# Performance work log

Hardware: AMD Instinct MI355X
Metric: run time of the kernel (lower is better)

The kernel has to match this reference:

```python
import jax, jax.numpy as jnp
from jax import lax

D_MODEL = 1024
BATCH = 4
SEQ = 8192
DEPTH = 2

HEAD_DIM = 64
ROT_DIM = HEAD_DIM // 4
ROPE_THETA = 500000.0
QBLK = 128

DILATED_GROUPS = ((128, 1), (512, 4), (2048, 16))
A_HEADS_PER_GROUP = 2
A_HEADS = A_HEADS_PER_GROUP * len(DILATED_GROUPS)
B_HEADS = 4
IDX_HEADS = 4
IDX_DIM = 64
DSA_TOPK = 256
C_HEADS = 4
D_HEADS = 4

N_BRANCH = 4
D_FF = 2816
LN_EPS = 1e-5
DEEPNORM_ALPHA = (2 * DEPTH) ** 0.25
DEEPNORM_BETA = (8 * DEPTH) ** -0.25

A_QKV_W = 3 * A_HEADS * HEAD_DIM
B_QKV_W = 3 * B_HEADS * HEAD_DIM
IDX_Q_W = IDX_HEADS * IDX_DIM
IDX_K_W = IDX_DIM
IDX_W_W = IDX_HEADS
C_QKV_W = 3 * C_HEADS * HEAD_DIM
D_QKV_W = 3 * D_HEADS * HEAD_DIM
FG_W = D_HEADS
GATE_W = N_BRANCH * D_MODEL
OFF_B = A_QKV_W
OFF_IQ = OFF_B + B_QKV_W
OFF_IK = OFF_IQ + IDX_Q_W
OFF_IW = OFF_IK + IDX_K_W
OFF_C = OFF_IW + IDX_W_W
OFF_D = OFF_C + C_QKV_W
OFF_FG = OFF_D + D_QKV_W
OFF_GATE = OFF_FG + FG_W
SPLIT_POINTS = [OFF_B, OFF_IQ, OFF_IK, OFF_IW, OFF_C, OFF_D, OFF_FG, OFF_GATE]

BRANCH_WIDTHS = (A_HEADS_PER_GROUP * HEAD_DIM, B_HEADS * HEAD_DIM, C_HEADS * HEAD_DIM, D_HEADS * HEAD_DIM)
BRANCH_OFFSETS = (0, BRANCH_WIDTHS[0], BRANCH_WIDTHS[0] + BRANCH_WIDTHS[1],
                  BRANCH_WIDTHS[0] + BRANCH_WIDTHS[1] + BRANCH_WIDTHS[2],
                  BRANCH_WIDTHS[0] + BRANCH_WIDTHS[1] + BRANCH_WIDTHS[2] + BRANCH_WIDTHS[3])


F32 = jnp.float32


def _layer_norm(x, g, b):
    xf = x.astype(F32)
    mu = jnp.mean(xf, axis=-1, keepdims=True)
    var = jnp.mean(jnp.square(xf - mu), axis=-1, keepdims=True)
    return ((xf - mu) * lax.rsqrt(var + LN_EPS) * g.astype(F32) + b.astype(F32)).astype(x.dtype)


def _modulate(h, shift, scale):
    return h * (1 + scale[:, None, :]) + shift[:, None, :]


def _swiglu(u, w_in, w_out):
    g, up = jnp.split(u @ w_in, 2, axis=-1)
    return (jax.nn.silu(g) * up) @ w_out


def _rope_partial(x, pos):
    half = ROT_DIM // 2
    inv_freq = ROPE_THETA ** (-(jnp.arange(half, dtype=F32) * (2.0 / ROT_DIM)))
    ang = pos.astype(F32)[:, None] * inv_freq[None, :]
    cos = jnp.cos(ang)[:, None, :]
    sin = jnp.sin(ang)[:, None, :]
    xr = x[..., :ROT_DIM].astype(F32)
    x1, x2 = xr[..., :half], xr[..., half:]
    rot = jnp.concatenate([x1 * cos - x2 * sin, x2 * cos + x1 * sin], axis=-1)
    return jnp.concatenate([rot.astype(x.dtype), x[..., ROT_DIM:]], axis=-1)


def _to_blocks(a):
    b, t = a.shape[:2]
    return a.reshape(b, t // QBLK, QBLK, *a.shape[2:]).swapaxes(0, 1)


def _from_blocks(a):
    nb, b, q = a.shape[:3]
    return a.swapaxes(0, 1).reshape(b, nb * q, *a.shape[3:])


def _dilated_window_attention(q, k, v, window, dilation):
    bsz, t, h, dh = q.shape
    span = window // dilation
    unit = dilation * span
    t_pad = -(-t // unit) * unit
    nb = t_pad // unit

    def prep(a):
        a = jnp.pad(a, ((0, 0), (0, t_pad - t), (0, 0), (0, 0)))
        a = a.reshape(bsz, t_pad // dilation, dilation, h, dh).transpose(0, 2, 3, 1, 4)
        return a.reshape(bsz, dilation, h, nb, span, dh)

    def with_prev(a):
        prev = jnp.pad(a, ((0, 0), (0, 0), (0, 0), (1, 0), (0, 0), (0, 0)))[:, :, :, :-1]
        return jnp.concatenate([prev, a], axis=4)

    qb = prep(q)
    kk = with_prev(prep(k))
    vv = with_prev(prep(v))
    s = jnp.einsum('brhnqe,brhnke->brhnqk', qb, kk, preferred_element_type=F32) * (dh ** -0.5)
    qi = jnp.arange(span)[:, None]
    kj = jnp.arange(2 * span)[None, :]
    dist = span + qi - kj
    band = (dist >= 0) & (dist <= span)
    before_start = (jnp.arange(nb) == 0)[:, None, None] & (kj < span)[None]
    mask = band[None] & ~before_start
    s = jnp.where(mask, s, -jnp.inf)
    lse = jax.nn.logsumexp(s, axis=-1)
    p = jnp.exp(s - lse[..., None])
    o = jnp.einsum('brhnqk,brhnke->brhnqe', p.astype(v.dtype), vv)
    o = o.reshape(bsz, dilation, h, t_pad // dilation, dh).transpose(0, 3, 1, 2, 4).reshape(bsz, t_pad, h, dh)[:, :t]
    lse = lse.reshape(bsz, dilation, h, t_pad // dilation).transpose(0, 3, 1, 2).reshape(bsz, t_pad, h)[:, :t]
    return o, lse


def _dsa_attention(q, k, v, q_idx, k_idx, w_idx):
    bsz, t, h, dh = q.shape
    topk = min(DSA_TOPK, t // 4)
    key_pos = jnp.arange(t)
    gather = jax.vmap(lambda arr, idx: arr[idx])

    def one_block(args):
        qb, qib, wb, t0 = args
        qpos = t0 + jnp.arange(QBLK)
        rel = jnp.maximum(jnp.einsum('bqhe,bse->bqhs', qib, k_idx, preferred_element_type=F32), 0.0)
        score = jnp.einsum('bqh,bqhs->bqs', wb.astype(F32), rel)
        causal = key_pos[None, :] <= qpos[:, None]
        score = jnp.where(causal[None], score, -jnp.inf)
        _, sel = lax.top_k(score, topk)
        valid = sel <= qpos[None, :, None]
        k_sel = gather(k, sel)
        v_sel = gather(v, sel)
        s = jnp.einsum('bqhe,bqkhe->bhqk', qb, k_sel, preferred_element_type=F32) * (dh ** -0.5)
        s = jnp.where(valid[:, None], s, -jnp.inf)
        p = jax.nn.softmax(s, axis=-1)
        return jnp.einsum('bhqk,bqkhe->bqhe', p.astype(v.dtype), v_sel)

    t0s = jnp.arange(t // QBLK) * QBLK
    out = lax.map(one_block, (_to_blocks(q), _to_blocks(q_idx), _to_blocks(w_idx), t0s))
    return _from_blocks(out)


def _stick_breaking_attention(q, k, v):
    bsz, t, h, dh = q.shape
    key_pos = jnp.arange(t)

    def one_block(args):
        qb, t0 = args
        qpos = t0 + jnp.arange(QBLK)
        z = jnp.einsum('bqhe,bshe->bhqs', qb, k, preferred_element_type=F32) * (dh ** -0.5)
        before = key_pos[None, :] < qpos[:, None]
        log_beta = jax.nn.log_sigmoid(z)
        log_keep = jnp.where(before, jax.nn.log_sigmoid(-z), 0.0)
        later = lax.cumsum(log_keep, axis=3, reverse=True) - log_keep
        a = jnp.where(before, jnp.exp(log_beta + later), 0.0)
        return jnp.einsum('bhqs,bshe->bqhe', a.astype(v.dtype), v)

    t0s = jnp.arange(t // QBLK) * QBLK
    return _from_blocks(lax.map(one_block, (_to_blocks(q), t0s)))


def _forgetting_attention(q, k, v, log_f):
    bsz, t, h, dh = q.shape
    cum = lax.cumsum(log_f, axis=1)
    cum_keys = cum.transpose(0, 2, 1)
    key_pos = jnp.arange(t)

    def one_block(args):
        qb, cq, t0 = args
        qpos = t0 + jnp.arange(QBLK)
        s = jnp.einsum('bqhe,bshe->bhqs', qb, k, preferred_element_type=F32) * (dh ** -0.5)
        s = s + cq.transpose(0, 2, 1)[..., None] - cum_keys[:, :, None, :]
        causal = key_pos[None, :] <= qpos[:, None]
        s = jnp.where(causal, s, -jnp.inf)
        p = jax.nn.softmax(s, axis=-1)
        return jnp.einsum('bhqs,bshe->bqhe', p.astype(v.dtype), v)

    t0s = jnp.arange(t // QBLK) * QBLK
    return _from_blocks(lax.map(one_block, (_to_blocks(q), _to_blocks(cum), t0s)))


def _hybrid_mixer(u, w_in, b_gate, b_forget, w_branch, w_out):
    bsz, t, _ = u.shape
    pos = jnp.arange(t)
    proj = u @ w_in
    a_qkv, b_qkv, i_q, i_k, i_w, c_qkv, d_qkv, f_logit, g_logit = jnp.split(proj, SPLIT_POINTS, axis=-1)

    def qkv(a, h):
        a = a.reshape(bsz, t, 3, h, HEAD_DIM)
        return a[:, :, 0], a[:, :, 1], a[:, :, 2]

    qa, ka, va = qkv(a_qkv, A_HEADS)
    qa, ka = _rope_partial(qa, pos), _rope_partial(ka, pos)
    outs, lses = [], []
    for g, (window, dilation) in enumerate(DILATED_GROUPS):
        hs = slice(g * A_HEADS_PER_GROUP, (g + 1) * A_HEADS_PER_GROUP)
        o, l = _dilated_window_attention(qa[:, :, hs], ka[:, :, hs], va[:, :, hs], window, dilation)
        outs.append(o)
        lses.append(l)
    wts = jax.nn.softmax(jnp.stack(lses), axis=0)
    y_a = jnp.sum(wts[..., None].astype(va.dtype) * jnp.stack(outs), axis=0).reshape(bsz, t, -1)

    qb, kb, vb = qkv(b_qkv, B_HEADS)
    qb, kb = _rope_partial(qb, pos), _rope_partial(kb, pos)
    q_idx = _rope_partial(i_q.reshape(bsz, t, IDX_HEADS, IDX_DIM), pos)
    k_idx = _rope_partial(i_k[:, :, None, :], pos)[:, :, 0]
    y_b = _dsa_attention(qb, kb, vb, q_idx, k_idx, i_w).reshape(bsz, t, -1)

    qc, kc, vc = qkv(c_qkv, C_HEADS)
    y_c = _stick_breaking_attention(qc, kc, vc).reshape(bsz, t, -1)

    qd, kd, vd = qkv(d_qkv, D_HEADS)
    log_f = jax.nn.log_sigmoid((f_logit + b_forget).astype(F32))
    y_d = _forgetting_attention(qd, kd, vd, log_f).reshape(bsz, t, -1)

    gates = jax.nn.sigmoid((g_logit + b_gate).astype(F32)).astype(u.dtype).reshape(bsz, t, N_BRANCH, D_MODEL)
    branches = (y_a, y_b, y_c, y_d)
    merged = gates[:, :, 0] * (y_a @ w_branch[BRANCH_OFFSETS[0]:BRANCH_OFFSETS[1]])
    for i in range(1, N_BRANCH):
        merged = merged + gates[:, :, i] * (branches[i] @ w_branch[BRANCH_OFFSETS[i]:BRANCH_OFFSETS[i + 1]])
    return merged @ w_out


def setup_inputs(seed: int = 0) -> dict:
    key = jax.random.key(seed)
    ks = jax.random.split(key, 16)
    D = D_MODEL

    def normal(k, shape, std):
        return jax.random.normal(k, shape, F32) * std

    std = D ** -0.5
    x = normal(ks[0], (BATCH, SEQ, D), 1.0)
    c = normal(ks[1], (BATCH, D), 1.0)
    ada_w = normal(ks[2], (DEPTH, D, 9 * D), 0.1 * std)
    ada_b = normal(ks[3], (DEPTH, 9 * D), 0.02)
    ln_g = 1.0 + normal(ks[4], (DEPTH, 3, D), 0.02)
    ln_b = normal(ks[5], (DEPTH, 3, D), 0.02)
    ffn_w_in = normal(ks[6], (DEPTH, 2, D, 2 * D_FF), std)
    ffn_w_out = normal(ks[7], (DEPTH, 2, D_FF, D), (D_FF ** -0.5) * DEEPNORM_BETA)

    pk = jax.random.split(ks[8], 13)

    def qkv_cols(k1, k2, h):
        return [normal(k1, (DEPTH, D, 2 * h * HEAD_DIM), std),
                normal(k2, (DEPTH, D, h * HEAD_DIM), std * DEEPNORM_BETA)]

    pieces = (qkv_cols(pk[0], pk[1], A_HEADS)
              + qkv_cols(pk[2], pk[3], B_HEADS)
              + [normal(pk[4], (DEPTH, D, IDX_Q_W), std),
                 normal(pk[5], (DEPTH, D, IDX_K_W), std),
                 normal(pk[6], (DEPTH, D, IDX_W_W), std)]
              + qkv_cols(pk[7], pk[8], C_HEADS)
              + qkv_cols(pk[9], pk[10], D_HEADS)
              + [normal(pk[11], (DEPTH, D, FG_W), std),
                 normal(pk[12], (DEPTH, D, GATE_W), std)])
    mix_w_in = jnp.concatenate(pieces, axis=-1)
    mix_b_gate = normal(ks[9], (DEPTH, GATE_W), 0.02)
    mix_b_forget = jax.random.uniform(ks[10], (DEPTH, D_HEADS), F32, 1.0, 4.0)
    bk = jax.random.split(ks[11], N_BRANCH)
    mix_w_branch = jnp.concatenate(
# ... rest of the reference not shown
```

## Files before the change

kernel.hip:

```cpp
#include <hip/hip_runtime.h>
#include <hip/hip_cooperative_groups.h>
#include <cstdio>
#include <cstdint>
namespace cg = cooperative_groups;

#define REP_TOPK 1
#define REP_AC 1
#define REP_FLASH 1
#define REP_MERGE 1
constexpr int NTHR = 512, NWV = 8;
constexpr int DM = 1024, SEQ = 8192, NTOK = 4 * 8192, DFF = 2816;
constexpr int NPROJ = 3840;
constexpr int PA = 0, PB = 1152, PIQ = 1920, PIK = 2176, PC = 2240, PD = 3008, PIW = 3776;
constexpr float ALPHA = 1.41421356237f;
constexpr size_t W_FIN0 = 0, W_FIN1 = 5767168, W_FOUT0 = 11534336, W_FOUT1 = 11534336 + 2883584, W_IN = 17301504,
                 W_GATE = 21233664, W_BR = 25427968, W_OUT = 26345472, WL_ELEMS = 27394048;
constexpr int LDS_BYTES = 144 * 1024;


typedef unsigned short bf16_t;
typedef short bf16x8 __attribute__((ext_vector_type(8)));
typedef float f32x4 __attribute__((ext_vector_type(4)));

struct Params {
    const float *x, *c, *ada_w, *ada_b, *ln_g, *ln_b, *ffn_w_in, *ffn_w_out, *mix_w_in, *mix_b_gate, *mix_b_forget, *mix_w_branch, *mix_w_out;
    float* out;
    bf16_t* wts; float* mod; float* rope; bf16_t* ubuf; bf16_t* act; bf16_t* proj; bf16_t* merged;
    float* iw; float* logf; float* cum; unsigned* maskb; bf16_t* ybuf;
    unsigned* bar;
};

__device__ __forceinline__ bf16_t f2bf(float f) { unsigned u = __float_as_uint(f); u += 0x7FFFu + ((u >> 16) & 1u); return (bf16_t)(u >> 16); }
__device__ __forceinline__ float bf2f(bf16_t h) { return __uint_as_float(((unsigned)h) << 16); }
__device__ __forceinline__ float blo(unsigned u) { return __uint_as_float(u << 16); }
__device__ __forceinline__ float bhi(unsigned u) { return __uint_as_float(u & 0xffff0000u); }
__device__ __forceinline__ int otid() { int t = threadIdx.x; asm volatile("" : "+v"(t)); return t; }
__device__ __forceinline__ float log_sigmoid(float x) { return fminf(x, 0.f) - log1pf(expf(-fabsf(x))); }

__device__ __forceinline__ int colmap(int mode, int n) {
    if (mode == 0) return n;
    if (mode == 1) { int q = n >> 8, r = n & 255; return r < 128 ? 128 * q + r : 2816 + 128 * q + (r - 128); }
    if (mode == 2) { if (n < 2240) return n; if (n < 3776) return n + 4; if (n < 3780) return 2240 + (n - 3776); if (n < 3784) return n; return -1; }
    return 3784 + n;
}
__device__ __forceinline__ void convert_job(const float* __restrict__ src, int K, int Nsrc, bf16_t* __restrict__ dst, int Ndst, int mode, char* smem) {
    float (*t)[33] = (float (*)[33])smem;
    const int tid = threadIdx.x, tx = tid & 31, ty = tid >> 5;
    const int kt_n = K / 64, ntiles = kt_n * (Ndst / 32);
    for (int tile = blockIdx.x; tile < ntiles; tile += gridDim.x) {
        const int k0 = (tile % kt_n) * 64, n0 = (tile / kt_n) * 32;
        const int sc = colmap(mode, n0 + tx);
        __syncthreads();
#pragma unroll
        for (int i = 0; i < 4; ++i) { const int k = ty + 16 * i; t[k][tx] = sc >= 0 ? src[(size_t)(k0 + k) * Nsrc + sc] : 0.f; }
        __syncthreads();
        const int kk = tid & 63, nb = tid >> 6;
#pragma unroll
        for (int i = 0; i < 4; ++i) { const int n = nb + 8 * i; dst[(size_t)(n0 + n) * K + k0 + kk] = f2bf(t[kk][n]); }
    }
}

__device__ __forceinline__ void phase_prologue(const Params& p, char* smem) {
    for (int l = 0; l < 2; ++l) {
        bf16_t* w = p.wts + (size_t)l * WL_ELEMS;
        convert_job(p.ffn_w_in + (size_t)(l * 2 + 0) * 1024 * 5632, 1024, 5632, w + W_FIN0, 5632, 1, smem);
        convert_job(p.ffn_w_in + (size_t)(l * 2 + 1) * 1024 * 5632, 1024, 5632, w + W_FIN1, 5632, 1, smem);
        convert_job(p.ffn_w_out + (size_t)(l * 2 + 0) * 2816 * 1024, 2816, 1024, w + W_FOUT0, 1024, 0, smem);
        convert_job(p.ffn_w_out + (size_t)(l * 2 + 1) * 2816 * 1024, 2816, 1024, w + W_FOUT1, 1024, 0, smem);
        convert_job(p.mix_w_in + (size_t)l * 1024 * 7880, 1024, 7880, w + W_IN, 3840, 2, smem);
        convert_job(p.mix_w_in + (size_t)l * 1024 * 7880, 1024, 7880, w + W_GATE, 4096, 3, smem);
        convert_job(p.mix_w_branch + (size_t)l * 896 * 1024, 896, 1024, w + W_BR, 1024, 0, smem);
        convert_job(p.mix_w_out + (size_t)l * 1024 * 1024, 1024, 1024, w + W_OUT, 1024, 0, smem);
    }
    for (int idx = blockIdx.x * NTHR + threadIdx.x; idx < SEQ * 8; idx += gridDim.x * NTHR) {
        const int t = idx >> 3, i = idx & 7;
        const float invf = powf(500000.0f, -(float)i * 0.125f);
        const float ang = (float)t * invf;
        p.rope[idx * 2 + 0] = cosf(ang);
        p.rope[idx * 2 + 1] = sinf(ang);
    }
    __syncthreads();
    float* scs = (float*)smem;
    float* red = scs + 4096;
    for (int i = threadIdx.x; i < 4096; i += NTHR) { const float v = p.c[i]; scs[i] = v / (1.f + expf(-v)); }
    __syncthreads();
    const int tid = threadIdx.x, cl = tid & 63, kq = tid >> 6;
    for (int item = blockIdx.x; item < 288; item += gridDim.x) {
        const int l = item / 144, col = (item % 144) * 64 + cl;
        float a0 = 0.f, a1 = 0.f, a2 = 0.f, a3 = 0.f;
// ... 158 lines not shown
    for (int c = 0; c < 4; ++c) { const uint4 v = r[c];
        a = fmaf(q[c * 8 + 0], blo(v.x), a); a = fmaf(q[c * 8 + 1], bhi(v.x), a); a = fmaf(q[c * 8 + 2], blo(v.y), a); a = fmaf(q[c * 8 + 3], bhi(v.y), a);
        a = fmaf(q[c * 8 + 4], blo(v.z), a); a = fmaf(q[c * 8 + 5], bhi(v.z), a); a = fmaf(q[c * 8 + 6], blo(v.w), a); a = fmaf(q[c * 8 + 7], bhi(v.w), a); }
    return a + __shfl_xor(a, 1);
}
__device__ __forceinline__ void axpy32(float (&o)[32], float sc, float pw, const bf16_t* row) {
    const uint4* r = (const uint4*)row;
#pragma unroll
    for (int c = 0; c < 4; ++c) { const uint4 v = r[c];
        o[c * 8 + 0] = fmaf(pw, blo(v.x), o[c * 8 + 0] * sc); o[c * 8 + 1] = fmaf(pw, bhi(v.x), o[c * 8 + 1] * sc);
        o[c * 8 + 2] = fmaf(pw, blo(v.y), o[c * 8 + 2] * sc); o[c * 8 + 3] = fmaf(pw, bhi(v.y), o[c * 8 + 3] * sc);
        o[c * 8 + 4] = fmaf(pw, blo(v.z), o[c * 8 + 4] * sc); o[c * 8 + 5] = fmaf(pw, bhi(v.z), o[c * 8 + 5] * sc);
        o[c * 8 + 6] = fmaf(pw, blo(v.w), o[c * 8 + 6] * sc); o[c * 8 + 7] = fmaf(pw, bhi(v.w), o[c * 8 + 7] * sc); }
}
__device__ __forceinline__ void store_row32(bf16_t* dst, const float (&o)[32], float sc) {
    uint4* r = (uint4*)dst;
#pragma unroll
    for (int c = 0; c < 4; ++c) { uint4 v;
        v.x = (unsigned)f2bf(o[c * 8 + 0] * sc) | ((unsigned)f2bf(o[c * 8 + 1] * sc) << 16); v.y = (unsigned)f2bf(o[c * 8 + 2] * sc) | ((unsigned)f2bf(o[c * 8 + 3] * sc) << 16);
        v.z = (unsigned)f2bf(o[c * 8 + 4] * sc) | ((unsigned)f2bf(o[c * 8 + 5] * sc) << 16); v.w = (unsigned)f2bf(o[c * 8 + 6] * sc) | ((unsigned)f2bf(o[c * 8 + 7] * sc) << 16);
        r[c] = v; }
}
__device__ __forceinline__ void zero32(float (&o)[32]) {
#pragma unroll
    for (int i = 0; i < 32; ++i) o[i] = 0.f;
}

typedef float f32x16 __attribute__((ext_vector_type(16)));
typedef short s16x4 __attribute__((ext_vector_type(4)));
constexpr int FK_PITCH = 72, FV_PITCH = 68;
__device__ __forceinline__ int crow16(int i, int hh) { return (i & 3) + 8 * (i >> 2) + 4 * hh; }
template <int KIND>
__device__ __forceinline__ void flash_unit(const Params& p, int b, int h, int qb, char* smem, int tid) {
    bf16_t* Ks = (bf16_t*)smem;
    bf16_t* Vt = Ks + 2 * 64 * FK_PITCH;
    float* ckl = (float*)(Vt + 2 * 64 * FV_PITCH);
    const int lane = tid & 63, w = tid >> 6, r = lane & 31, hh = lane >> 5;
    const int QOFF = KIND == 0 ? PD : (KIND == 1 ? PB : PC), YOFF = KIND == 0 ? 640 : (KIND == 1 ? 128 : 384);
    const int q0 = qb * 256, qw0 = q0 + 32 * w, tq = qw0 + r;
    const size_t tokb = (size_t)b * SEQ, tok = tokb + tq;
    const float L2E = 1.44269504089f, C1 = 0.125f * 1.44269504089f;
    bf16x8 qf[4];
#pragma unroll
    for (int ks = 0; ks < 4; ++ks) qf[ks] = *(const bf16x8*)(p.proj + tok * NPROJ + QOFF + h * 64 + 16 * ks + 8 * hh);
    float cql = 0.f; if (KIND == 0) cql = p.cum[tok * 4 + h] * L2E;
    const unsigned* mrow = p.maskb + tok * 256;
    f32x16 o0, o1;
#pragma unroll
    for (int i = 0; i < 16; ++i) { o0[i] = 0.f; o1[i] = 0.f; }
    float mrun = -INFINITY, lrun = 0.f;
    const int ntiles = 4 * (qb + 1);
    const int skey = tid >> 3, sch = tid & 7;
    const bf16_t* kg = p.proj + (tokb + skey) * NPROJ + QOFF + 256 + h * 64 + sch * 8;
    const int jfirst = KIND == 2 ? ntiles - 1 : 0;
    uint4 kreg = *(const uint4*)(kg + (size_t)jfirst * 64 * NPROJ), vreg = *(const uint4*)(kg + (size_t)jfirst * 64 * NPROJ + 256);
    float creg = 0.f; if (KIND == 0 && tid < 64) creg = p.cum[(tokb + tid) * 4 + h] * L2E;
    uint2 mreg = make_uint2(0u, 0u); if (KIND == 1) mreg = *(const uint2*)(mrow);
    float run = 0.f;
#pragma unroll 1
    for (int jj = 0; jj < ntiles; ++jj) {
        const int j = KIND == 2 ? ntiles - 1 - jj : jj;
        const int buf = jj & 1;
        bf16_t* ksb = Ks + buf * 64 * FK_PITCH; bf16_t* vtb = Vt + buf * 64 * FV_PITCH; float* cb = ckl + buf * 64;
        *(uint4*)&ksb[skey * FK_PITCH + sch * 8] = kreg;
        {
            bf16_t* vd = vtb + (sch * 8) * FV_PITCH + skey;
            vd[0 * FV_PITCH] = (bf16_t)(vreg.x & 0xffffu); vd[1 * FV_PITCH] = (bf16_t)(vreg.x >> 16);
            vd[2 * FV_PITCH] = (bf16_t)(vreg.y & 0xffffu); vd[3 * FV_PITCH] = (bf16_t)(vreg.y >> 16);
            vd[4 * FV_PITCH] = (bf16_t)(vreg.z & 0xffffu); vd[5 * FV_PITCH] = (bf16_t)(vreg.z >> 16);
            vd[6 * FV_PITCH] = (bf16_t)(vreg.w & 0xffffu); vd[7 * FV_PITCH] = (bf16_t)(vreg.w >> 16);
        }
        if (KIND == 0 && tid < 64) cb[tid] = creg;
        const uint2 mw = mreg;
        if (KIND == 2) { if (__syncthreads_and(run < -60.f)) break; }
        else __syncthreads();
        if (jj + 1 < ntiles) {
            const int jn = KIND == 2 ? j - 1 : j + 1;
            const bf16_t* kn = kg + (size_t)jn * 64 * NPROJ;
            kreg = *(const uint4*)kn; vreg = *(const uint4*)(kn + 256);
            if (KIND == 0 && tid < 64) creg = p.cum[(tokb + jn * 64 + tid) * 4 + h] * L2E;
            if (KIND == 1) mreg = *(const uint2*)(mrow + 2 * jn);
        }
#pragma unroll
        for (int sb = 0; sb < 2; ++sb) {
            const int sub = KIND == 2 ? 1 - sb : sb;
            const int kb = 64 * j + 32 * sub;
            if (KIND == 2 ? (kb > qw0) : (kb > qw0 + 31)) continue;
            f32x16 x;
#pragma unroll
            for (int i = 0; i < 16; ++i) x[i] = 0.f;
#pragma unroll
            for (int ks = 0; ks < 4; ++ks) {
                const bf16x8 a = *(const bf16x8*)&ksb[(32 * sub + r) * FK_PITCH + 16 * ks + 8 * hh];
                x = __builtin_amdgcn_mfma_f32_32x32x16_bf16(a, qf[ks], x, 0, 0, 0);
            }
            if (KIND == 2) {
                const bool diag = (kb == qw0);
                float lk[16], sg[4];
#pragma unroll
                for (int g = 0; g < 4; ++g) {
                    float acc = 0.f;
#pragma unroll
                    for (int e = 0; e < 4; ++e) {
                        const float z = x[4 * g + e] * 0.125f;
                        float lb = fminf(z, 0.f) - 0.69314718056f * __builtin_amdgcn_logf(1.f + __builtin_amdgcn_exp2f(-fabsf(z) * L2E));
                        float l1 = lb - z;
                        if (diag && (kb + 8 * g + 4 * hh + e >= tq)) { lb = -INFINITY; l1 = 0.f; }
                        x[4 * g + e] = lb; lk[4 * g + e] = l1; acc += l1;
                    }
                    sg[g] = acc;
                }
                float sp[4];
#pragma unroll
                for (int g = 0; g < 4; ++g) sp[g] = __shfl_xor(sg[g], 32);
                float after = 0.f;
#pragma unroll
                for (int g = 3; g >= 0; --g) {
                    const float aft = run + after + (hh == 0 ? sp[g] : 0.f);
                    float suf = 0.f;
#pragma unroll
                    for (int e = 3; e >= 0; --e) { const float lb = x[4 * g + e]; x[4 * g + e] = __builtin_amdgcn_exp2f((lb + aft + suf) * L2E); suf += lk[4 * g + e]; }
                    after += sg[g] + sp[g];
                }
                run += after;
            }
            float mt = -INFINITY;
            if (KIND == 0) {
                const bool diag = kb + 31 > qw0;
#pragma unroll
                for (int g = 0; g < 4; ++g) {
                    const f32x4 ck = *(const f32x4*)&cb[32 * sub + 8 * g + 4 * hh];
#pragma unroll
                    for (int e = 0; e < 4; ++e) {
                        float s = fmaf(x[4 * g + e], C1, cql - ck[e]);
                        if (diag && (kb + 8 * g + 4 * hh + e > tq)) s = -INFINITY;
                        x[4 * g + e] = s; mt = fmaxf(mt, s);
                    }
                }
            } else if (KIND == 1) {
                const unsigned wbits = sub == 0 ? mw.x : mw.y;
#pragma unroll
                for (int i = 0; i < 16; ++i) {
                    float s = x[i] * C1;
                    if (!((wbits >> crow16(i, hh)) & 1u)) s = -INFINITY;
                    x[i] = s; mt = fmaxf(mt, s);
                }
            }
            if (KIND != 2) {
            mt = fmaxf(mt, __shfl_xor(mt, 32));
            const float mnew = fmaxf(mrun, mt), msafe = (mnew == -INFINITY) ? 0.f : mnew;
            const float alpha = __builtin_amdgcn_exp2f(mrun - msafe);
            float ps = 0.f;
#pragma unroll
            for (int i = 0; i < 16; ++i) { const float e = __builtin_amdgcn_exp2f(x[i] - msafe); x[i] = e; ps += e; }
            lrun = lrun * alpha + ps; mrun = mnew;
#pragma unroll
            for (int i = 0; i < 16; ++i) { o0[i] *= alpha; o1[i] *= alpha; }
            }
            bf16x8 pf[2];
#pragma unroll
            for (int s = 0; s < 2; ++s) {
                unsigned pk[4];
#pragma unroll
                for (int e = 0; e < 4; ++e) pk[e] = (unsigned)f2bf(x[8 * s + 2 * e]) | ((unsigned)f2bf(x[8 * s + 2 * e + 1]) << 16);
                pf[s] = __builtin_bit_cast(bf16x8, (uint4){pk[0], pk[1], pk[2], pk[3]});
            }
#pragma unroll
            for (int s = 0; s < 2; ++s) {
#pragma unroll
                for (int dt = 0; dt < 2; ++dt) {
                    const bf16_t* vp = vtb + (32 * dt + r) * FV_PITCH + 32 * sub + 16 * s + 4 * hh;
                    const s16x4 lo = *(const s16x4*)vp, hi = *(const s16x4*)(vp + 8);
                    const bf16x8 vf = __builtin_shufflevector(lo, hi, 0, 1, 2, 3, 4, 5, 6, 7);
                    if (dt == 0) o0 = __builtin_amdgcn_mfma_f32_32x32x16_bf16(vf, pf[s], o0, 0, 0, 0);
                    else o1 = __builtin_amdgcn_mfma_f32_32x32x16_bf16(vf, pf[s], o1, 0, 0, 0);
                }
            }
        }
    }
    const float ltot = lrun + __shfl_xor(lrun, 32), inv = KIND == 2 ? 1.f : 1.f / ltot;
    bf16_t* yo = p.ybuf + tok * 896 + YOFF + h * 64;
#pragma unroll
    for (int g = 0; g < 4; ++g) {
        uint2 w0, w1;
        w0.x = (unsigned)f2bf(o0[4 * g] * inv) | ((unsigned)f2bf(o0[4 * g + 1] * inv) << 16); w0.y = (unsigned)f2bf(o0[4 * g + 2] * inv) | ((unsigned)f2bf(o0[4 * g + 3] * inv) << 16);
        w1.x = (unsigned)f2bf(o1[4 * g] * inv) | ((unsigned)f2bf(o1[4 * g + 1] * inv) << 16); w1.y = (unsigned)f2bf(o1[4 * g + 2] * inv) | ((unsigned)f2bf(o1[4 * g + 3] * inv) << 16);
        *(uint2*)(yo + 8 * g + 4 * hh) = w0; *(uint2*)(yo + 32 + 8 * g + 4 * hh) = w1;
    }
}
__device__ __forceinline__ void phase_attn_a(const Params& p, char* smem) {
    const int tid = otid(), lane = tid & 63, w = tid >> 6, r = lane & 31, hh = lane >> 5;
    bf16_t* vt = (bf16_t*)smem + w * (64 * 36);
    const float C1 = 0.125f * 1.44269504089f;
    __syncthreads();
    for (int item = blockIdx.x * NWV + w; item < 2048; item += gridDim.x * NWV) {
        const int hp = item & 1, rho = (item >> 1) & 15, m = (item >> 5) & 15, b = item >> 9;
        const size_t tokb = (size_t)b * SEQ;
        const int tq = 512 * m + rho + 16 * r;
        f32x16 o0, o1;
#pragma unroll
        for (int i = 0; i < 16; ++i) { o0[i] = 0.f; o1[i] = 0.f; }
        float mrun = -INFINITY, lrun = 0.f;
#pragma unroll 1
        for (int g = 0; g < 3; ++g) {
            const int d = g == 0 ? 1 : (g == 1 ? 4 : 16), c = 16 / d, head = 2 * g + hp, nsub = g == 0 ? 20 : (g == 1 ? 8 : 5);
            const int res = rho & (d - 1), n0 = (512 * m + rho - res) / d, nq = n0 + c * r, nmax = n0 + 31 * c, ks0 = n0 - 128;
            bf16x8 qf[4];
#pragma unroll
            for (int ks = 0; ks < 4; ++ks) qf[ks] = *(const bf16x8*)(p.proj + (tokb + tq) * NPROJ + PA + head * 64 + 16 * ks + 8 * hh);
            const bf16_t* kcol = p.proj + tokb * NPROJ + PA + 384 + head * 64;
#pragma unroll 1
            for (int st = 0; st < nsub; ++st) {
                const int kbase = ks0 + 32 * st;
                if (kbase + 31 < 0) continue;
                int kk = kbase + r; kk = kk < 0 ? 0 : (kk > nmax ? nmax : kk);
                const bf16_t* krow = kcol + (size_t)(kk * d + res) * NPROJ + 8 * hh;
                bf16x8 a[4];
#pragma unroll
                for (int ks = 0; ks < 4; ++ks) a[ks] = *(const bf16x8*)(krow + 16 * ks);
                int kv = kbase + (lane >> 1); kv = kv < 0 ? 0 : (kv > nmax ? nmax : kv);
                const uint4* vrow = (const uint4*)(kcol + (size_t)(kv * d + res) * NPROJ + 384 + (lane & 1) * 32);
                uint4 vv[4];
#pragma unroll
                for (int q = 0; q < 4; ++q) vv[q] = vrow[q];
                f32x16 x;
#pragma unroll
                for (int i = 0; i < 16; ++i) x[i] = 0.f;
#pragma unroll
                for (int ks = 0; ks < 4; ++ks) x = __builtin_amdgcn_mfma_f32_32x32x16_bf16(a[ks], qf[ks], x, 0, 0, 0);
                {
                    bf16_t* vd = vt + ((lane & 1) * 32) * 36 + (lane >> 1);
#pragma unroll
                    for (int q = 0; q < 4; ++q) {
                        vd[(8 * q + 0) * 36] = (bf16_t)(vv[q].x & 0xffffu); vd[(8 * q + 1) * 36] = (bf16_t)(vv[q].x >> 16);
                        vd[(8 * q + 2) * 36] = (bf16_t)(vv[q].y & 0xffffu); vd[(8 * q + 3) * 36] = (bf16_t)(vv[q].y >> 16);
                        vd[(8 * q + 4) * 36] = (bf16_t)(vv[q].z & 0xffffu); vd[(8 * q + 5) * 36] = (bf16_t)(vv[q].z >> 16);
                        vd[(8 * q + 6) * 36] = (bf16_t)(vv[q].w & 0xffffu); vd[(8 * q + 7) * 36] = (bf16_t)(vv[q].w >> 16);
                    }
                }
                float mt = -INFINITY;
#pragma unroll
                for (int i = 0; i < 16; ++i) {
                    const int ki = kbase + crow16(i, hh), dist = nq - ki;
                    float s = x[i] * C1;
                    if (ki < 0 || dist < 0 || dist > 128) s = -INFINITY;
                    x[i] = s; mt = fmaxf(mt, s);
                }
                mt = fmaxf(mt, __shfl_xor(mt, 32));
                const float mnew = fmaxf(mrun, mt), msafe = (mnew == -INFINITY) ? 0.f : mnew;
                const float alpha = __builtin_amdgcn_exp2f(mrun - msafe);
                float ps = 0.f;
#pragma unroll
                for (int i = 0; i < 16; ++i) { const float e = __builtin_amdgcn_exp2f(x[i] - msafe); x[i] = e; ps += e; }
                lrun = lrun * alpha + ps; mrun = mnew;
#pragma unroll
                for (int i = 0; i < 16; ++i) { o0[i] *= alpha; o1[i] *= alpha; }
                bf16x8 pf[2];
#pragma unroll
                for (int s = 0; s < 2; ++s) {
                    unsigned pk[4];
#pragma unroll
                    for (int e = 0; e < 4; ++e) pk[e] = (unsigned)f2bf(x[8 * s + 2 * e]) | ((unsigned)f2bf(x[8 * s + 2 * e + 1]) << 16);
                    pf[s] = __builtin_bit_cast(bf16x8, (uint4){pk[0], pk[1], pk[2], pk[3]});
                }
                asm volatile("s_waitcnt lgkmcnt(0)" ::: "memory");
#pragma unroll
                for (int s = 0; s < 2; ++s) {
#pragma unroll
                    for (int dt = 0; dt < 2; ++dt) {
                        const bf16_t* vp = vt + (32 * dt + r) * 36 + 16 * s + 4 * hh;
                        const s16x4 lo = *(const s16x4*)vp, hi = *(const s16x4*)(vp + 8);
                        const bf16x8 vf = __builtin_shufflevector(lo, hi, 0, 1, 2, 3, 4, 5, 6, 7);
                        if (dt == 0) o0 = __builtin_amdgcn_mfma_f32_32x32x16_bf16(vf, pf[s], o0, 0, 0, 0);
                        else o1 = __builtin_amdgcn_mfma_f32_32x32x16_bf16(vf, pf[s], o1, 0, 0, 0);
                    }
                }
                asm volatile("s_waitcnt lgkmcnt(0)" ::: "memory");
            }
        }
        const float ltot = lrun + __shfl_xor(lrun, 32), inv = 1.f / ltot;
        bf16_t* yo = p.ybuf + (tokb + tq) * 896 + hp * 64;
#pragma unroll
        for (int g = 0; g < 4; ++g) {
            uint2 w0, w1;
            w0.x = (unsigned)f2bf(o0[4 * g] * inv) | ((unsigned)f2bf(o0[4 * g + 1] * inv) << 16); w0.y = (unsigned)f2bf(o0[4 * g + 2] * inv) | ((unsigned)f2bf(o0[4 * g + 3] * inv) << 16);
            w1.x = (unsigned)f2bf(o1[4 * g] * inv) | ((unsigned)f2bf(o1[4 * g + 1] * inv) << 16); w1.y = (unsigned)f2bf(o1[4 * g + 2] * inv) | ((unsigned)f2bf(o1[4 * g + 3] * inv) << 16);
            *(uint2*)(yo + 8 * g + 4 * hh) = w0; *(uint2*)(yo + 32 + 8 * g + 4 * hh) = w1;
        }
    }
}
__device__ __forceinline__ void phase_flash(const Params& p, char* smem) {
    const int tid = otid();
    for (int it = blockIdx.x; it < 768; it += gridDim.x) {
        const int kind = it >> 8, c = it & 255, bh = c & 15, qs = c >> 4;
#pragma unroll 1
        for (int half = 0; half < 2; ++half) {
            const int qb = half ? 31 - qs : qs;
            __syncthreads();
            if (kind == 0) flash_unit<0>(p, bh >> 2, bh & 3, qb, smem, tid);
            else if (kind == 1) flash_unit<1>(p, bh >> 2, bh & 3, qb, smem, tid);
            else flash_unit<2>(p, bh >> 2, bh & 3, qb, smem, tid);
        }
    }
}
__device__ __forceinline__ void phase_scan(const Params& p, char* smem) {
    double* part = (double*)smem;
    const int tid = otid();
    for (int item = blockIdx.x; item < 16; item += gridDim.x) {
        const int b = item >> 2, h = item & 3;
        const float* lf = p.logf + ((size_t)b * SEQ + tid * 16) * 4 + h;
        double s = 0.0;
        for (int i = 0; i < 16; ++i) s += (double)lf[i * 4];
        __syncthreads();
        part[tid] = s;
        __syncthreads();
        if (tid == 0) { double r = 0.0; for (int i = 0; i < NTHR; ++i) { const double v = part[i]; part[i] = r; r += v; } }
        __syncthreads();
        double r = part[tid];
        float* cm = p.cum + ((size_t)b * SEQ + tid * 16) * 4 + h;
        for (int i = 0; i < 16; ++i) { r += (double)lf[i * 4]; cm[i * 4] = (float)r; }
    }
}
__device__ __forceinline__ unsigned f2key(float f) { const unsigned u = __float_as_uint(f); return (u & 0x80000000u) ? ~u : (u | 0x80000000u); }
constexpr int HPITCH = 1028;
template <int PASS>
__device__ __forceinline__ void idx_pass(const Params& p, size_t tokb, int t0, int ktmax, const bf16x8 (&qf)[4][4], float w0, float w1, float w2, float w3,
                                         unsigned* hist, const unsigned* qpre, unsigned* gtb, unsigned* eqb, int lane, int w) {
    const int r = lane & 31, hh = lane >> 5, tq = t0 + r;
    unsigned pre = 0u; if (PASS >= 1) pre = qpre[r];
    unsigned* hrow = hist + r * HPITCH;
    const bf16_t* kbase = p.proj + (tokb + r) * NPROJ + PIK + 8 * hh;
    uint4 an[4];
    if (w <= ktmax) {
#pragma unroll
        for (int ks = 0; ks < 4; ++ks) an[ks] = *(const uint4*)(kbase + (size_t)w * 32 * NPROJ + 16 * ks);
    }
#pragma unroll 1
    for (int kt = w; kt <= ktmax; kt += 8) {
        bf16x8 a[4];
#pragma unroll
        for (int ks = 0; ks < 4; ++ks) a[ks] = __builtin_bit_cast(bf16x8, an[ks]);
        if (kt + 8 <= ktmax) {
#pragma unroll
            for (int ks = 0; ks < 4; ++ks) an[ks] = *(const uint4*)(kbase + (size_t)(kt + 8) * 32 * NPROJ + 16 * ks);
        }
        f32x16 x0, x1, x2, x3;
#pragma unroll
        for (int i = 0; i < 16; ++i) { x0[i] = 0.f; x1[i] = 0.f; x2[i] = 0.f; x3[i] = 0.f; }
#pragma unroll
        for (int ks = 0; ks < 4; ++ks) {
            x0 = __builtin_amdgcn_mfma_f32_32x32x16_bf16(a[ks], qf[0][ks], x0, 0, 0, 0);
            x1 = __builtin_amdgcn_mfma_f32_32x32x16_bf16(a[ks], qf[1][ks], x1, 0, 0, 0);
            x2 = __builtin_amdgcn_mfma_f32_32x32x16_bf16(a[ks], qf[2][ks], x2, 0, 0, 0);
            x3 = __builtin_amdgcn_mfma_f32_32x32x16_bf16(a[ks], qf[3][ks], x3, 0, 0, 0);
        }
        const int kb = kt * 32;
        const bool diag = (kt == ktmax);
        unsigned gw = 0u, ew = 0u;
#pragma unroll
        for (int i = 0; i < 16; ++i) {
            float v = w0 * fmaxf(x0[i], 0.f);
            v = fmaf(w1, fmaxf(x1[i], 0.f), v); v = fmaf(w2, fmaxf(x2[i], 0.f), v); v = fmaf(w3, fmaxf(x3[i], 0.f), v);
            v += 0.0f;
            const unsigned key = f2key(v);
            const int kr = crow16(i, hh);
            const bool valid = !diag || (kb + kr <= tq);
            if (PASS == 0) { if (valid) { const unsigned d = key >> 21; atomicAdd(&hrow[d >> 1], (d & 1u) ? 65536u : 1u); } }
            if (PASS == 1) { if (valid && (key >> 21) == pre) { const unsigned d = (key >> 10) & 2047u; atomicAdd(&hrow[d >> 1], (d & 1u) ? 65536u : 1u); } }
            if (PASS == 2) { if (valid && (key >> 10) == pre) { const unsigned d = key & 1023u; atomicAdd(&hrow[d >> 1], (d & 1u) ? 65536u : 1u); } }
// ... 373 lines not shown
        sum = 0u; cnt = 0u; mine = 0u;
#pragma unroll
        for (unsigned j = 0; j < 16; ++j) { const unsigned c = xb_ld(&bar[XB_XCNT(j)]); sum += c; cnt += (c > 0u) ? 1u : 0u; mine = (j == x) ? c : mine; }
        if (sum == G) break;
        __builtin_amdgcn_s_sleep(1);
        if ((++sp & 255u) == 0u) { if (xb_ld(&bar[XB_TMO])) break; if (sp > XB_SPIN_CAP) { atomicAdd(&bar[XB_TMO], 1u); break; } }
    }
    nloc = mine > 0u ? mine : 1u; nx = cnt > 0u ? cnt : 1u;
}

__device__ __forceinline__ void xcd_barrier(const XcdBarrier& b) {
    asm volatile("s_waitcnt vmcnt(0)" ::: "memory");
    __syncthreads();
    if (threadIdx.x == 0) {
        unsigned* bar = b.bar;
        __builtin_amdgcn_s_waitcnt(0);
        unsigned nloc = b.st[0], nx = b.st[1];
        if (nloc == 0u) { xcd_barrier_complete(bar, b.x, nloc, nx); b.st[0] = nloc; b.st[1] = nx; }
        const unsigned old = xb_add(&bar[XB_XSUB(b.x)], 1u);
        const unsigned gen = old / nloc;
        if (old + 1u == (gen + 1u) * nloc) {
            __builtin_amdgcn_fence(__ATOMIC_RELEASE, "agent");
            asm volatile("s_waitcnt vmcnt(0)" ::: "memory");
            const unsigned og = xb_add(&bar[XB_TOP], 1u);
            const unsigned tg = og / nx;
            if (og + 1u == (tg + 1u) * nx) xb_add(&bar[XB_TOPGEN], 1u);
            else XB_SPIN(xb_ld(&bar[XB_TOPGEN]) == tg, bar);
            __builtin_amdgcn_fence(__ATOMIC_ACQUIRE, "agent");
            xb_add(&bar[XB_XGEN(b.x)], 1u);
            asm volatile("s_waitcnt vmcnt(0)" ::: "memory");
        } else {
            XB_SPIN(xb_ld(&bar[XB_XGEN(b.x)]) == gen, bar);
            __builtin_amdgcn_fence(__ATOMIC_ACQUIRE, "agent");
            asm volatile("s_waitcnt vmcnt(0)" ::: "memory");
        }
    }
    __syncthreads();
}

template <class Epi>
__device__ __forceinline__ void run_gemm(PG8_LAS unsigned char* lds, const bf16_t* A, const bf16_t* Bt, int N, int K, const Epi& E) {
    pg8::Gemm g{A, Bt, NTOK, N, K}; pg8::StaticOrder S; S.init(NTOK, N, (int)gridDim.x, (int)blockIdx.x);
    pg8::gemm_phase<Epi, pg8::StaticOrder, true, true>(lds, g, S, E);
}

__global__ void __launch_bounds__(NTHR, 2) mega_kernel(Params p) {
    extern __shared__ __attribute__((aligned(16))) unsigned char lds_raw[];
    PG8_LAS unsigned char* lds = (PG8_LAS unsigned char*)lds_raw;
    char* smem = (char*)lds_raw;
    cg::grid_group grid = cg::this_grid();
    volatile LAS unsigned* xst = (volatile LAS unsigned*)(lds + LDS_BYTES - 16);
    if (threadIdx.x == 0) { xst[0] = 0u; xst[1] = 0u; }
    __syncthreads();
    const XcdBarrier xbar = xcd_barrier_post(p.bar, xst);
    phase_prologue(p, smem);
    grid.sync();
    phase_u0(p);
    xcd_barrier(xbar);
#define LL(v) ({ int l_ = (v); asm volatile("" : "+s"(l_)); l_; })
#define WL(v) (p.wts + (size_t)(v) * WL_ELEMS)
#define ML(v) (p.mod + (size_t)(v) * 4 * 9216)
#pragma unroll 1
    for (int l = 0; l < 2; ++l) {
        { const int k = LL(l); run_gemm(lds, p.ubuf, WL(k) + W_FIN0, 5632, 1024, pg8::EpiSwiGLU{p.act}); }
        xcd_barrier(xbar);
        { const int k = LL(l); run_gemm(lds, p.act, WL(k) + W_FOUT0, 1024, DFF, pg8::EpiRes{k == 0 ? p.x : p.out, p.out, ML(k), 0, 0.5f}); }
        xcd_barrier(xbar);
        phase_ln(p, LL(l), 0, true);
        xcd_barrier(xbar);
        { const int k = LL(l); run_gemm(lds, p.ubuf, WL(k) + W_IN, NPROJ, 1024, pg8::EpiInproj{p.proj, p.rope, p.iw, p.logf, p.mix_b_forget + k * 4}); }
        xcd_barrier(xbar);
        for (int rep = 0; rep < REP_TOPK; ++rep) phase_topk(p, smem);
        phase_scan(p, smem);
        for (int rep = 0; rep < REP_AC; ++rep) phase_attn_a(p, smem);
        xcd_barrier(xbar);
        for (int rep = 0; rep < REP_FLASH; ++rep) phase_flash(p, smem);
        xcd_barrier(xbar);
        for (int rep = 0; rep < REP_MERGE; ++rep) phase_merge(p, LL(l), smem);
        xcd_barrier(xbar);
        { const int k = LL(l); run_gemm(lds, p.merged, WL(k) + W_OUT, 1024, 1024, pg8::EpiRes{p.out, p.out, ML(k), 1, 1.0f}); }
        xcd_barrier(xbar);
        phase_ln(p, LL(l), 1, true);
        xcd_barrier(xbar);
        { const int k = LL(l); run_gemm(lds, p.ubuf, WL(k) + W_FIN1, 5632, 1024, pg8::EpiSwiGLU{p.act}); }
        xcd_barrier(xbar);
        { const int k = LL(l); run_gemm(lds, p.act, WL(k) + W_FOUT1, 1024, DFF, pg8::EpiRes{p.out, p.out, ML(k), 2, 0.5f}); }
        xcd_barrier(xbar);
        { const int k = LL(l); phase_ln(p, k, 2, k == 0); }
        if (l == 0) xcd_barrier(xbar);
    }
}

extern "C" void kernel_launch(void* const* d_in, const int* in_sizes, int n_in, void* d_out, int out_size, void* d_ws, size_t ws_size, hipStream_t stream) {
    Params p{};
    p.x = (const float*)d_in[0]; p.c = (const float*)d_in[1]; p.ada_w = (const float*)d_in[2]; p.ada_b = (const float*)d_in[3];
    p.ln_g = (const float*)d_in[4]; p.ln_b = (const float*)d_in[5]; p.ffn_w_in = (const float*)d_in[6]; p.ffn_w_out = (const float*)d_in[7];
    p.mix_w_in = (const float*)d_in[8]; p.mix_b_gate = (const float*)d_in[9]; p.mix_b_forget = (const float*)d_in[10];
    p.mix_w_branch = (const float*)d_in[11]; p.mix_w_out = (const float*)d_in[12];
    p.out = (float*)d_out;
    char* ws = (char*)d_ws; size_t off = 0;
    auto take = [&](size_t bytes) { char* r = ws + off; off += (bytes + 255) & ~(size_t)255; return r; };
    p.wts = (bf16_t*)take(2 * WL_ELEMS * 2);
    p.mod = (float*)take(2 * 4 * 9216 * 4);
    p.rope = (float*)take(SEQ * 16 * 4);
    p.ubuf = (bf16_t*)take((size_t)NTOK * 1024 * 2);
    p.act = (bf16_t*)(ws + off);
    p.proj = (bf16_t*)take((size_t)NTOK * NPROJ * 2);
    p.merged = p.proj;
    p.iw = (float*)take((size_t)NTOK * 16); p.logf = (float*)take((size_t)NTOK * 16); p.cum = (float*)take((size_t)NTOK * 16);
    p.maskb = (unsigned*)take((size_t)NTOK * 1024);
    p.ybuf = (bf16_t*)take((size_t)NTOK * 896 * 2);
    p.bar = (unsigned*)take(XCD_BAR_WORDS * 4);
    if (off > ws_size) { fprintf(stderr, "workspace too small: need %zu have %zu\n", off, ws_size); return; }
    static int grid_blocks = 0;
    if (!grid_blocks) {
        int dev = 0, cus = 0, per_cu = 0;
        (void)hipGetDevice(&dev);
        (void)hipDeviceGetAttribute(&cus, hipDeviceAttributeMultiprocessorCount, dev);
        (void)hipFuncSetAttribute((const void*)mega_kernel, hipFuncAttributeMaxDynamicSharedMemorySize, LDS_BYTES);
        (void)hipOccupancyMaxActiveBlocksPerMultiprocessor(&per_cu, mega_kernel, NTHR, LDS_BYTES);
        if (per_cu < 1) per_cu = 1;
        if (per_cu > 1) per_cu = 1;
        grid_blocks = cus * per_cu;
    }
    (void)hipMemsetAsync(p.bar, 0, XCD_BAR_WORDS * 4, stream);
    void* args[] = {&p};
    hipError_t e = hipLaunchCooperativeKernel((void*)mega_kernel, dim3(grid_blocks), dim3(NTHR), args, LDS_BYTES, stream);
    if (e != hipSuccess) fprintf(stderr, "cooperative launch failed: %s (grid %d)\n", hipGetErrorString(e), grid_blocks);
}
```

Baseline: 8.108 ms.

## Add bounded early exit for forgetting attention by processing key tiles in reverse

Forgetting attention (FoX) now walks key tiles from newest to oldest. It computes a per-(batch, head) maximum key norm during the cumulative-sum scan and stops once a Cauchy-Schwarz bound on the remaining logits, after the decay term, falls far enough below the running max. Online-softmax rescaling of the output accumulators is skipped when alpha is 1 across the wave. bf16 packing uses the hardware v_cvt_pk_bf16_f32 instruction. The barrier handle is rebuilt at each call site, which may reduce register pressure. The exit threshold leaves a small approximation in which tail keys are dropped, and the scan phase does extra reads of the key data.

```diff
diff --git a/kernel.hip b/kernel.hip
--- a/kernel.hip
+++ b/kernel.hip
@@ -27,7 +27,7 @@
     float* out;
     bf16_t* wts; float* mod; float* rope; bf16_t* ubuf; bf16_t* act; bf16_t* proj; bf16_t* merged;
     float* iw; float* logf; float* cum; unsigned* maskb; bf16_t* ybuf;
-    unsigned* bar;
+    unsigned* bar; float* kmax;
 };
 
 __device__ __forceinline__ bf16_t f2bf(float f) { unsigned u = __float_as_uint(f); u += 0x7FFFu + ((u >> 16) & 1u); return (bf16_t)(u >> 16); }
@@ -35,6 +35,7 @@
 __device__ __forceinline__ float blo(unsigned u) { return __uint_as_float(u << 16); }
 __device__ __forceinline__ float bhi(unsigned u) { return __uint_as_float(u & 0xffff0000u); }
 __device__ __forceinline__ int otid() { int t = threadIdx.x; asm volatile("" : "+v"(t)); return t; }
+__device__ __forceinline__ unsigned pk_bf16(float lo, float hi) { unsigned r; asm volatile("v_cvt_pk_bf16_f32 %0, %1, %2" : "=v"(r) : "v"(lo), "v"(hi)); return r; }
 __device__ __forceinline__ float log_sigmoid(float x) { return fminf(x, 0.f) - log1pf(expf(-fabsf(x))); }
 
 __device__ __forceinline__ int colmap(int mode, int n) {
@@ -299,14 +300,26 @@
     const int ntiles = 4 * (qb + 1);
     const int skey = tid >> 3, sch = tid & 7;
     const bf16_t* kg = p.proj + (tokb + skey) * NPROJ + QOFF + 256 + h * 64 + sch * 8;
-    const int jfirst = KIND == 2 ? ntiles - 1 : 0;
+    constexpr bool REV = (KIND != 1);
+    const int jfirst = REV ? ntiles - 1 : 0;
     uint4 kreg = *(const uint4*)(kg + (size_t)jfirst * 64 * NPROJ), vreg = *(const uint4*)(kg + (size_t)jfirst * 64 * NPROJ + 256);
-    float creg = 0.f; if (KIND == 0 && tid < 64) creg = p.cum[(tokb + tid) * 4 + h] * L2E;
+    float creg = 0.f; if (KIND == 0 && tid < 64) creg = p.cum[(tokb + jfirst * 64 + tid) * 4 + h] * L2E;
+    float qbound = 0.f, cend = 0.f;
+    if (KIND == 0) {
+        float ss = 0.f;
+#pragma unroll
+        for (int ks = 0; ks < 4; ++ks)
+#pragma unroll
+            for (int e = 0; e < 8; ++e) { const float f = bf2f((bf16_t)qf[ks][e]); ss = fmaf(f, f, ss); }
+        ss += __shfl_xor(ss, 32);
+        qbound = sqrtf(ss) * p.kmax[b * 4 + h] * C1 * 1.001f + cql;
+        cend = p.cum[(tokb + jfirst * 64 + 63) * 4 + h] * L2E;
+    }
     uint2 mreg = make_uint2(0u, 0u); if (KIND == 1) mreg = *(const uint2*)(mrow);
     float run = 0.f;
 #pragma unroll 1
     for (int jj = 0; jj < ntiles; ++jj) {
-        const int j = KIND == 2 ? ntiles - 1 - jj : jj;
+        const int j = REV ? ntiles - 1 - jj : jj;
         const int buf = jj & 1;
         bf16_t* ksb = Ks + buf * 64 * FK_PITCH; bf16_t* vtb = Vt + buf * 64 * FV_PITCH; float* cb = ckl + buf * 64;
         *(uint4*)&ksb[skey * FK_PITCH + sch * 8] = kreg;
@@ -320,9 +333,11 @@
         if (KIND == 0 && tid < 64) cb[tid] = creg;
         const uint2 mw = mreg;
         if (KIND == 2) { if (__syncthreads_and(run < -60.f)) break; }
+        else if (KIND == 0) { if (__syncthreads_and(qbound - cend < mrun - 51.f)) break; }
         else __syncthreads();
         if (jj + 1 < ntiles) {
-            const int jn = KIND == 2 ? j - 1 : j + 1;
+            const int jn = REV ? j - 1 : j + 1;
+            if (KIND == 0) cend = p.cum[(tokb + jn * 64 + 63) * 4 + h] * L2E;
             const bf16_t* kn = kg + (size_t)jn * 64 * NPROJ;
             kreg = *(const uint4*)kn; vreg = *(const uint4*)(kn + 256);
             if (KIND == 0 && tid < 64) creg = p.cum[(tokb + jn * 64 + tid) * 4 + h] * L2E;
@@ -330,7 +345,7 @@
         }
 #pragma unroll
         for (int sb = 0; sb < 2; ++sb) {
-            const int sub = KIND == 2 ? 1 - sb : sb;
+            const int sub = REV ? 1 - sb : sb;
             const int kb = 64 * j + 32 * sub;
             if (KIND == 2 ? (kb > qw0) : (kb > qw0 + 31)) continue;
             f32x16 x;
@@ -401,15 +416,17 @@
 #pragma unroll
             for (int i = 0; i < 16; ++i) { const float e = __builtin_amdgcn_exp2f(x[i] - msafe); x[i] = e; ps += e; }
             lrun = lrun * alpha + ps; mrun = mnew;
-#pragma unroll
-            for (int i = 0; i < 16; ++i) { o0[i] *= alpha; o1[i] *= alpha; }
+            if (__any(alpha != 1.f)) {
+#pragma unroll
+                for (int i = 0; i < 16; ++i) { o0[i] *= alpha; o1[i] *= alpha; }
+            }
             }
             bf16x8 pf[2];
 #pragma unroll
             for (int s = 0; s < 2; ++s) {
                 unsigned pk[4];
 #pragma unroll
-                for (int e = 0; e < 4; ++e) pk[e] = (unsigned)f2bf(x[8 * s + 2 * e]) | ((unsigned)f2bf(x[8 * s + 2 * e + 1]) << 16);
+                for (int e = 0; e < 4; ++e) pk[e] = pk_bf16(x[8 * s + 2 * e], x[8 * s + 2 * e + 1]);
                 pf[s] = __builtin_bit_cast(bf16x8, (uint4){pk[0], pk[1], pk[2], pk[3]});
             }
 #pragma unroll
@@ -507,7 +524,7 @@
                 for (int s = 0; s < 2; ++s) {
                     unsigned pk[4];
 #pragma unroll
-                    for (int e = 0; e < 4; ++e) pk[e] = (unsigned)f2bf(x[8 * s + 2 * e]) | ((unsigned)f2bf(x[8 * s + 2 * e + 1]) << 16);
+                    for (int e = 0; e < 4; ++e) pk[e] = pk_bf16(x[8 * s + 2 * e], x[8 * s + 2 * e + 1]);
                     pf[s] = __builtin_bit_cast(bf16x8, (uint4){pk[0], pk[1], pk[2], pk[3]});
                 }
                 asm volatile("s_waitcnt lgkmcnt(0)" ::: "memory");
@@ -552,16 +569,27 @@
 }
 __device__ __forceinline__ void phase_scan(const Params& p, char* smem) {
     double* part = (double*)smem;
+    float* pm = (float*)(part + NTHR);
     const int tid = otid();
     for (int item = blockIdx.x; item < 16; item += gridDim.x) {
         const int b = item >> 2, h = item & 3;
         const float* lf = p.logf + ((size_t)b * SEQ + tid * 16) * 4 + h;
         double s = 0.0;
         for (int i = 0; i < 16; ++i) s += (double)lf[i * 4];
+        float kmx = 0.f;
+        for (int i = 0; i < 16; ++i) {
+            const uint4* kr = (const uint4*)(p.proj + ((size_t)b * SEQ + tid * 16 + i) * NPROJ + PD + 256 + h * 64);
+            float ss = 0.f;
+#pragma unroll
+            for (int c = 0; c < 8; ++c) { const uint4 v = kr[c];
+                ss = fmaf(blo(v.x), blo(v.x), ss); ss = fmaf(bhi(v.x), bhi(v.x), ss); ss = fmaf(blo(v.y), blo(v.y), ss); ss = fmaf(bhi(v.y), bhi(v.y), ss);
+                ss = fmaf(blo(v.z), blo(v.z), ss); ss = fmaf(bhi(v.z), bhi(v.z), ss); ss = fmaf(blo(v.w), blo(v.w), ss); ss = fmaf(bhi(v.w), bhi(v.w), ss); }
+            kmx = fmaxf(kmx, ss);
+        }
         __syncthreads();
-        part[tid] = s;
+        part[tid] = s; pm[tid] = kmx;
         __syncthreads();
-        if (tid == 0) { double r = 0.0; for (int i = 0; i < NTHR; ++i) { const double v = part[i]; part[i] = r; r += v; } }
+        if (tid == 0) { double r = 0.0; float mm = 0.f; for (int i = 0; i < NTHR; ++i) { const double v = part[i]; part[i] = r; r += v; mm = fmaxf(mm, pm[i]); } p.kmax[item] = sqrtf(mm); }
         __syncthreads();
         double r = part[tid];
         float* cm = p.cum + ((size_t)b * SEQ + tid * 16) * 4 + h;
@@ -1041,42 +1069,43 @@
     volatile LAS unsigned* xst = (volatile LAS unsigned*)(lds + LDS_BYTES - 16);
     if (threadIdx.x == 0) { xst[0] = 0u; xst[1] = 0u; }
     __syncthreads();
-    const XcdBarrier xbar = xcd_barrier_post(p.bar, xst);
+    (void)xcd_barrier_post(p.bar, xst);
+#define GBAR() do { XcdBarrier xb_; xb_.bar = p.bar; xb_.x = xb_xcc_id(); xb_.st = (volatile LAS unsigned*)(lds + LDS_BYTES - 16); xcd_barrier(xb_); } while (0)
     phase_prologue(p, smem);
     grid.sync();
     phase_u0(p);
-    xcd_barrier(xbar);
+    GBAR();
 #define LL(v) ({ int l_ = (v); asm volatile("" : "+s"(l_)); l_; })
 #define WL(v) (p.wts + (size_t)(v) * WL_ELEMS)
 #define ML(v) (p.mod + (size_t)(v) * 4 * 9216)
 #pragma unroll 1
     for (int l = 0; l < 2; ++l) {
         { const int k = LL(l); run_gemm(lds, p.ubuf, WL(k) + W_FIN0, 5632, 1024, pg8::EpiSwiGLU{p.act}); }
-        xcd_barrier(xbar);
+        GBAR();
         { const int k = LL(l); run_gemm(lds, p.act, WL(k) + W_FOUT0, 1024, DFF, pg8::EpiRes{k == 0 ? p.x : p.out, p.out, ML(k), 0, 0.5f}); }
-        xcd_barrier(xbar);
+        GBAR();
         phase_ln(p, LL(l), 0, true);
-        xcd_barrier(xbar);
+        GBAR();
         { const int k = LL(l); run_gemm(lds, p.ubuf, WL(k) + W_IN, NPROJ, 1024, pg8::EpiInproj{p.proj, p.rope, p.iw, p.logf, p.mix_b_forget + k * 4}); }
-        xcd_barrier(xbar);
+        GBAR();
         for (int rep = 0; rep < REP_TOPK; ++rep) phase_topk(p, smem);
         phase_scan(p, smem);
         for (int rep = 0; rep < REP_AC; ++rep) phase_attn_a(p, smem);
-        xcd_barrier(xbar);
+        GBAR();
         for (int rep = 0; rep < REP_FLASH; ++rep) phase_flash(p, smem);
-        xcd_barrier(xbar);
+        GBAR();
         for (int rep = 0; rep < REP_MERGE; ++rep) phase_merge(p, LL(l), smem);
-        xcd_barrier(xbar);
+        GBAR();
         { const int k = LL(l); run_gemm(lds, p.merged, WL(k) + W_OUT, 1024, 1024, pg8::EpiRes{p.out, p.out, ML(k), 1, 1.0f}); }
-        xcd_barrier(xbar);
+        GBAR();
         phase_ln(p, LL(l), 1, true);
-        xcd_barrier(xbar);
+        GBAR();
         { const int k = LL(l); run_gemm(lds, p.ubuf, WL(k) + W_FIN1, 5632, 1024, pg8::EpiSwiGLU{p.act}); }
-        xcd_barrier(xbar);
+        GBAR();
         { const int k = LL(l); run_gemm(lds, p.act, WL(k) + W_FOUT1, 1024, DFF, pg8::EpiRes{p.out, p.out, ML(k), 2, 0.5f}); }
-        xcd_barrier(xbar);
+        GBAR();
         { const int k = LL(l); phase_ln(p, k, 2, k == 0); }
-        if (l == 0) xcd_barrier(xbar);
+        if (l == 0) GBAR();
     }
 }
 
@@ -1100,6 +1129,7 @@
     p.maskb = (unsigned*)take((size_t)NTOK * 1024);
     p.ybuf = (bf16_t*)take((size_t)NTOK * 896 * 2);
     p.bar = (unsigned*)take(XCD_BAR_WORDS * 4);
+    p.kmax = (float*)take(256);
     if (off > ws_size) { fprintf(stderr, "workspace too small: need %zu have %zu\n", off, ws_size); return; }
     static int grid_blocks = 0;
     if (!grid_blocks) {
```

Result: faster. 7.561 ms (-6.7%).
